# Performance work log

Hardware: AMD Instinct MI355X
Metric: run time of the kernel (lower is better)

The kernel has to match this reference:

```python
import math
import jax, jax.numpy as jnp
from jax import lax

D_MODEL = 1024
BATCH = 8
SEQ = 2048
DEPTH = 1
DEC_BATCH = 16
DEC_SEQ = 2048

N_META = 16
SSM_HEADS = 16
SSM_HEAD_DIM = 64
D_SSM = SSM_HEADS * SSM_HEAD_DIM
SSM_GROUPS = 2
HEADS_PER_GROUP = SSM_HEADS // SSM_GROUPS
D_STATE = 128
D_CONV = 5
D_CONV_CH = D_SSM + 2 * SSM_GROUPS * D_STATE
CHUNK = 128
META_PAD = CHUNK - N_META
MLA_HEADS = 8
QK_NOPE_DIM = 64
QK_ROPE_DIM = 32
V_HEAD_DIM = 64
Q_LORA_RANK = 384
KV_LORA_RANK = 256
D_ATTN = MLA_HEADS * V_HEAD_DIM
ROPE_THETA = 10000.0
Q_BLOCK = 128
D_MIX = D_SSM + D_ATTN
SPLIT_Z = D_SSM
SPLIT_XBC = SPLIT_Z + D_CONV_CH
SPLIT_DT = SPLIT_XBC + 2 * SSM_HEADS
SPLIT_CQ = SPLIT_DT + Q_LORA_RANK
SPLIT_CKV = SPLIT_CQ + KV_LORA_RANK
D_IN_PROJ = SPLIT_CKV + QK_ROPE_DIM
PEER_HEADS = 8
N_KEYS = 128
N_EXPERTS = N_KEYS * N_KEYS
PEER_TOPK = 16
D_KEY = 256
D_SUBKEY = D_KEY // 2
PEER_BLOCK = 256
DEEPNORM_ALPHA = (2.0 * DEPTH) ** 0.25
DEEPNORM_BETA = (8.0 * DEPTH) ** -0.25
EPS = 1e-5


def layer_norm(x, g, b):
    xf = x.astype(jnp.float32)
    mu = jnp.mean(xf, -1, keepdims=True)
    var = jnp.mean(jnp.square(xf - mu), -1, keepdims=True)
    return ((xf - mu) * lax.rsqrt(var + EPS) * g.astype(jnp.float32) + b.astype(jnp.float32)).astype(x.dtype)


def rms_norm(x, g):
    xf = x.astype(jnp.float32)
    ms = jnp.mean(jnp.square(xf), -1, keepdims=True)
    return (xf * lax.rsqrt(ms + EPS) * g.astype(jnp.float32)).astype(x.dtype)


def depthwise_conv(x, w, bias):
    c = x.shape[-1]
    y = lax.conv_general_dilated(x, w[:, None, :].astype(x.dtype), window_strides=(1,),
                                 padding=[(D_CONV // 2, D_CONV // 2)],
                                 dimension_numbers=("NWC", "WIO", "NWC"), feature_group_count=c)
    return y + bias.astype(x.dtype)


def segsum(a):
    t = a.shape[-1]
    cs = jnp.cumsum(a, -1)
    d = cs[..., :, None] - cs[..., None, :]
    mask = jnp.tril(jnp.ones((t, t), dtype=bool))
    return jnp.where(mask, d, -jnp.inf)


def ssd_chunked(xdt, da, bm, cm):
    b, lp = xdt.shape[:2]
    nc = lp // CHUNK
    x = xdt.reshape(b, nc, CHUNK, SSM_GROUPS, HEADS_PER_GROUP, SSM_HEAD_DIM)
    bc = bm.reshape(b, nc, CHUNK, SSM_GROUPS, D_STATE)
    cc = cm.reshape(b, nc, CHUNK, SSM_GROUPS, D_STATE)
    a = da.reshape(b, nc, CHUNK, SSM_GROUPS, HEADS_PER_GROUP).transpose(0, 3, 4, 1, 2)
    a_cs = jnp.cumsum(a, -1)
    lmat = jnp.exp(segsum(a))
    cb = jnp.einsum("bclgn,bcsgn->bcgls", cc, bc)
    y_diag = jnp.einsum("bcgls,bghcls,bcsghp->bclghp", cb, lmat, x)
    decay_states = jnp.exp(a_cs[..., -1:] - a_cs)
    states = jnp.einsum("bclgn,bghcl,bclghp->bcghpn", bc, decay_states, x)
    states = jnp.concatenate([jnp.zeros_like(states[:, :1]), states], axis=1)
    a_last = jnp.pad(a_cs[..., -1], ((0, 0), (0, 0), (0, 0), (1, 0)))
    chunk_decay = jnp.exp(segsum(a_last))
    new_states = jnp.einsum("bghzc,bcghpn->bzghpn", chunk_decay, states)
    prev_states = new_states[:, :-1]
    y_off = jnp.einsum("bclgn,bcghpn,bghcl->bclghp", cc, prev_states, jnp.exp(a_cs))
    return (y_diag + y_off).reshape(b, lp, SSM_GROUPS, HEADS_PER_GROUP, SSM_HEAD_DIM)


def rope_tables(pos):
    half = QK_ROPE_DIM // 2
    inv = ROPE_THETA ** (-jnp.arange(half, dtype=jnp.float32) / half)
    ang = pos[:, None] * inv[None, :]
    return jnp.cos(ang), jnp.sin(ang)


def apply_rope(x, cos, sin):
    x1, x2 = jnp.split(x, 2, axis=-1)
    return jnp.concatenate([x1 * cos - x2 * sin, x1 * sin + x2 * cos], -1).astype(x.dtype)


def block_attention(q_nope, q_rope, k_nope, k_rope, v):
    b, l, h, _ = q_nope.shape
    nb = -(-l // Q_BLOCK)
    pad = nb * Q_BLOCK - l

    def to_blocks(t):
        t = jnp.pad(t, ((0, 0), (0, pad), (0, 0), (0, 0)))
        return t.reshape(b, nb, Q_BLOCK, h, t.shape[-1]).transpose(1, 0, 2, 3, 4)

    scale = 1.0 / math.sqrt(QK_NOPE_DIM + QK_ROPE_DIM)

    def one_block(qb):
        qn, qr = qb
        s = jnp.einsum("bqhd,bkhd->bhqk", qn, k_nope) + jnp.einsum("bqhr,bkr->bhqk", qr, k_rope)
        pr = jax.nn.softmax(s.astype(jnp.float32) * scale, axis=-1)
        return jnp.einsum("bhqk,bkhd->bqhd", pr.astype(v.dtype), v)

    o = lax.map(one_block, (to_blocks(q_nope), to_blocks(q_rope)))
    return o.transpose(1, 0, 2, 3, 4).reshape(b, nb * Q_BLOCK, h, V_HEAD_DIM)[:, :l]


def pad_front(t):
    return jnp.pad(t, [(0, 0), (META_PAD, 0)] + [(0, 0)] * (t.ndim - 2))


def hybrid_mixer(h, pos, p):
    b, l, _ = h.shape
    proj = h @ p["w_in"]
    z = proj[..., :SPLIT_Z]
    xbc = proj[..., SPLIT_Z:SPLIT_XBC]
    dt_raw = proj[..., SPLIT_XBC:SPLIT_DT].astype(jnp.float32)
    c_q = proj[..., SPLIT_DT:SPLIT_CQ]
    c_kv = proj[..., SPLIT_CQ:SPLIT_CKV]
    k_rope = proj[..., SPLIT_CKV:]

    xbc = jax.nn.silu(depthwise_conv(xbc, p["conv_w"], p["conv_b"]))
    xs = xbc[..., :D_SSM].reshape(b, l, SSM_GROUPS, HEADS_PER_GROUP, SSM_HEAD_DIM)
    bm = xbc[..., D_SSM:D_SSM + SSM_GROUPS * D_STATE].reshape(b, l, SSM_GROUPS, D_STATE)
    cm = xbc[..., D_SSM + SSM_GROUPS * D_STATE:].reshape(b, l, SSM_GROUPS, D_STATE)
    gh = (SSM_GROUPS, HEADS_PER_GROUP)
    dt_f = jax.nn.softplus(dt_raw[..., :SSM_HEADS] + p["dt_bias_fwd"].astype(jnp.float32)).reshape(b, l, *gh)
    dt_b = jax.nn.softplus(dt_raw[..., SSM_HEADS:] + p["dt_bias_bwd"].astype(jnp.float32)).reshape(b, l, *gh)
    a_f = -jnp.exp(p["a_log_fwd"].astype(jnp.float32)).reshape(gh)
    a_b = -jnp.exp(p["a_log_bwd"].astype(jnp.float32)).reshape(gh)
    xs_p, bm_p, cm_p = pad_front(xs), pad_front(bm), pad_front(cm)
    dt_f_p, dt_b_p = pad_front(dt_f), pad_front(dt_b)
    y_f = ssd_chunked(xs_p * dt_f_p[..., None], dt_f_p * a_f, bm_p, cm_p)
    flip = lambda t: jnp.flip(t, axis=1)
    y_b = flip(ssd_chunked(flip(xs_p * dt_b_p[..., None]), flip(dt_b_p * a_b), flip(bm_p), flip(cm_p)))
    y = (y_f + y_b)[:, META_PAD:] + p["d_skip"].astype(jnp.float32).reshape(*gh, 1) * xs
    y = y.reshape(b, l, D_SSM).astype(h.dtype)
    y_ssm = rms_norm(y * jax.nn.silu(z), p["ssm_norm_g"])

    q = (rms_norm(c_q, p["q_norm_g"]) @ p["w_uq"]).reshape(b, l, MLA_HEADS, QK_NOPE_DIM + QK_ROPE_DIM)
    kv = (rms_norm(c_kv, p["kv_norm_g"]) @ p["w_ukv"]).reshape(b, l, MLA_HEADS, QK_NOPE_DIM + V_HEAD_DIM)
    cos, sin = rope_tables(pos)
    q_nope = q[..., :QK_NOPE_DIM]
    q_rope = apply_rope(q[..., QK_NOPE_DIM:], cos[:, None, :], sin[:, None, :])
    k_nope = kv[..., :QK_NOPE_DIM]
    v = kv[..., QK_NOPE_DIM:]
    k_rope = apply_rope(k_rope, cos, sin)
    o = block_attention(q_nope, q_rope, k_nope, k_rope, v).reshape(b, l, D_ATTN)
    y_attn = rms_norm(o.astype(h.dtype), p["attn_norm_g"])

    return jnp.concatenate([y_ssm, y_attn], axis=-1) @ p["w_out"]


def peer_ffn(h, p):
    b, l, d = h.shape
    t = b * l
    nblk = -(-t // PEER_BLOCK)
    xt = jnp.pad(h.reshape(t, d), ((0, nblk * PEER_BLOCK - t), (0, 0))).reshape(nblk, PEER_BLOCK, d)
    w_q, sub_keys, u_tab, v_tab = p["peer_w_query"], p["peer_sub_keys"], p["peer_u"], p["peer_v"]

    def block(xb):
        q = (xb @ w_q).reshape(PEER_BLOCK, PEER_HEADS, 2, D_SUBKEY)
        s1 = jnp.einsum("thd,hnd->thn", q[:, :, 0], sub_keys[0]).astype(jnp.float32)
        s2 = jnp.einsum("thd,hnd->thn", q[:, :, 1], sub_keys[1]).astype(jnp.float32)
        v1, i1 = lax.top_k(s1, PEER_TOPK)
        v2, i2 = lax.top_k(s2, PEER_TOPK)
        cand = (v1[..., :, None] + v2[..., None, :]).reshape(PEER_BLOCK, PEER_HEADS, PEER_TOPK * PEER_TOPK)
        cidx = (i1[..., :, None] * N_KEYS + i2[..., None, :]).reshape(PEER_BLOCK, PEER_HEADS, PEER_TOPK * PEER_TOPK)
        top_s, sel = lax.top_k(cand, PEER_TOPK)
        experts = jnp.take_along_axis(cidx, sel, axis=-1)
        g = jax.nn.softmax(top_s, axis=-1)
        u = jnp.take(u_tab, experts, axis=0)
        act = jax.nn.gelu(jnp.einsum("thkd,td->thk", u, xb).astype(jnp.float32), approximate=False)
        ve = jnp.take(v_tab, experts, axis=0)
        return jnp.einsum("thk,thkd->td", (g * act).astype(ve.dtype), ve)

    out = lax.map(block, xt).reshape(nblk * PEER_BLOCK, d)[:t]
    return out.reshape(b, l, d).astype(h.dtype)


def encode(x, meta_tokens, ln_in_g, ln_in_b, layer_params):
    b, s, _ = x.shape
    meta = jnp.broadcast_to(meta_tokens.astype(x.dtype)[None], (b, N_META, D_MODEL))
    h = layer_norm(jnp.concatenate([meta, x], axis=1), ln_in_g, ln_in_b)
    pos = jnp.arange(s + N_META, dtype=jnp.float32)
    for li in range(DEPTH):
        p = {k: w[li] for k, w in layer_params.items()}
        h = layer_norm(DEEPNORM_ALPHA * h + hybrid_mixer(h, pos, p), p["ln1_g"], p["ln1_b"])
        h = layer_norm(DEEPNORM_ALPHA * h + peer_ffn(h, p), p["ln2_g"], p["ln2_b"])
    return h[:, N_META:]


def setup_inputs(seed: int = 0) -> dict:
    key = jax.random.key(seed)
    ks = jax.random.split(key, 32)
    nrm = lambda k, shape, s: jax.random.normal(k, shape, jnp.float32) * s
    gain = lambda k, n: 1.0 + 0.02 * jax.random.normal(k, (DEPTH, n), jnp.float32)
    bias = lambda k, n: 0.02 * jax.random.normal(k, (DEPTH, n), jnp.float32)

    def dt_bias(k):
        dt = jnp.exp(jax.random.uniform(k, (DEPTH, SSM_HEADS), jnp.float32, math.log(1e-3), math.log(1e-1)))
        return dt + jnp.log(-jnp.expm1(-dt))

    return {
        "x_prompt": jax.random.normal(ks[0], (BATCH, SEQ, D_MODEL), jnp.float32),
        "x_sample": jax.random.normal(ks[1], (DEC_BATCH, DEC_SEQ, D_MODEL), jnp.float32),
# ... rest of the reference not shown
```

## Files before the change

kernel.hip:

```cpp
#include <hip/hip_runtime.h>
#include <hip/hip_cooperative_groups.h>
#include <cstdio>
#include <cstdint>
namespace cg = cooperative_groups;

typedef unsigned short bf16_t;
typedef short bf16x8 __attribute__((ext_vector_type(8)));
typedef float f32x4 __attribute__((ext_vector_type(4)));
typedef float f32x16 __attribute__((ext_vector_type(16)));
typedef unsigned u32x4 __attribute__((ext_vector_type(4)));
typedef unsigned u32x2 __attribute__((ext_vector_type(2)));

#define NTHREADS 512
#define LAS __attribute__((address_space(3)))
constexpr int DM = 1024;
constexpr int NSEQ = 24, SEQ = 2048, NMETA = 16, LSEQ = 2064;
constexpr int TX = NSEQ * SEQ;
constexpr int TM = TX + NMETA;
constexpr int TP = 49408;
constexpr int LP = 2176, NCH = 17, MPAD = 112;
constexpr int DINP = 3328;
constexpr float EPS = 1e-5f;
constexpr float ALPHA = 1.189207115002721f;
constexpr size_t LDS_BYTES = 160 * 1024;

struct Params {
  const float *x_prompt, *x_sample, *meta, *ln_in_g, *ln_in_b, *w_in, *conv_w, *conv_b,
      *dt_bias_f, *dt_bias_b, *a_log_f, *a_log_b, *d_skip, *ssm_norm_g, *q_norm_g, *w_uq, *kv_norm_g, *w_ukv,
      *attn_norm_g, *w_out, *ln1_g, *ln1_b, *peer_wq, *peer_sk, *peer_u, *peer_v, *ln2_g, *ln2_b;
  float* out;
  bf16_t *h0, *WinT, *WuqT, *WkT, *WvT, *WoutT, *WpT, *z, *xbc_raw, *rest, *cqn, *ckvn, *kr;
  float *dtv, *Pv, *Atot;
  bf16_t *XT, *Cm, *Bm, *BmT;
  bf16_t *q, *Kb, *vT, *o, *Y, *Yb2, *ycat, *h1;
  unsigned char *Uq, *Vq;
  unsigned char* h1q;
  float *su, *sv, *sx;
  bf16_t* pd;
  bf16_t* pre2;
  unsigned char* cq;
  float* csc;
  unsigned* bar;
  bf16_t* pre;
  unsigned short* experts;
  float* gates;
};

__device__ __forceinline__ int phase_tid() { int t = threadIdx.x; asm volatile("" : "+v"(t)); return t; }
__device__ __forceinline__ void lds_barrier() {
  asm volatile("s_waitcnt lgkmcnt(0)" ::: "memory");
  __builtin_amdgcn_s_barrier();
  asm volatile("" ::: "memory");
}
__device__ __forceinline__ float bf2f(bf16_t v) { return __uint_as_float(((unsigned)v) << 16); }
__device__ __forceinline__ float bflo(unsigned v) { return __uint_as_float(v << 16); }
__device__ __forceinline__ float bfhi(unsigned v) { return __uint_as_float(v & 0xffff0000u); }
typedef __bf16 bf16x2_t __attribute__((ext_vector_type(2)));
typedef float f32x2_t __attribute__((ext_vector_type(2)));
__device__ __forceinline__ unsigned pk_bf16(float lo, float hi) {
  f32x2_t f = {lo, hi};
  bf16x2_t b = __builtin_convertvector(f, bf16x2_t);
  return __builtin_bit_cast(unsigned, b);
}
__device__ __forceinline__ bf16_t f2bf(float f) { return (bf16_t)(pk_bf16(f, 0.f) & 0xffffu); }
__device__ __forceinline__ float wave_sum(float v) {
#pragma unroll
  for (int o = 32; o >= 1; o >>= 1) v += __shfl_xor(v, o);
  return v;
}
__device__ __forceinline__ float silu_f(float x) { return x * __builtin_amdgcn_rcpf(1.f + __expf(-x)); }
__device__ __forceinline__ int row_of(int seq, int pos) { return pos < NMETA ? TX + pos : seq * SEQ + pos - NMETA; }
__device__ __forceinline__ bf16x8 as_bf16x8(u32x4 v) { return __builtin_bit_cast(bf16x8, v); }

__device__ void transpose_convert(const float* in, bf16_t* out, int R, int C, int CP, char* smem) {
  float* tile = (float*)smem;
  const int tr = (R + 63) / 64, tc = (CP + 63) / 64;
  for (int t = blockIdx.x; t < tr * tc; t += gridDim.x) {
    const int r0 = (t / tc) * 64, c0 = (t % tc) * 64;
    __syncthreads();
    for (int i = phase_tid(); i < 4096; i += NTHREADS) {
      int r = i >> 6, c = i & 63;
      float v = 0.f;
      if (r0 + r < R && c0 + c < C) v = in[(size_t)(r0 + r) * C + c0 + c];
      tile[r * 65 + c] = v;
    }
    __syncthreads();
    for (int i = phase_tid(); i < 4096; i += NTHREADS) {
      int c = i >> 6, r = i & 63;
      if (r0 + r < R && c0 + c < CP) out[(size_t)(c0 + c) * R + r0 + r] = f2bf(tile[r * 65 + c]);
    }
  }
}

__device__ void fold_peer(const Params& p, char* smem) {
  float* wq_s = (float*)smem;
  float* sk_s = wq_s + 32 * 128;
  for (int item = blockIdx.x; item < 16 * 32; item += gridDim.x) {
    const int hj2 = item >> 5, k0 = (item & 31) * 32;
    const int h = hj2 >> 1, j = hj2 & 1;
    const float* skp = p.peer_sk + (size_t)(j * 8 + h) * 128 * 128;
    __syncthreads();
    for (int i = phase_tid(); i < 32 * 128; i += NTHREADS) {
      int k = i >> 7, d = i & 127;
      wq_s[i] = p.peer_wq[(size_t)(k0 + k) * 2048 + hj2 * 128 + d];
    }
    for (int i = phase_tid(); i < 128 * 128; i += NTHREADS) {
      int n = i >> 7, d = i & 127;
      sk_s[n * 129 + d] = skp[i];
    }
    __syncthreads();
    const int n = phase_tid() & 127, kq = phase_tid() >> 7;
    float acc[8];
#pragma unroll
    for (int i = 0; i < 8; ++i) acc[i] = 0.f;
    for (int d = 0; d < 128; ++d) {
      float s = sk_s[n * 129 + d];
#pragma unroll
      for (int i = 0; i < 8; ++i) acc[i] += wq_s[(kq * 8 + i) * 128 + d] * s;
    }
    u32x4 v;
    v[0] = pk_bf16(acc[0], acc[1]); v[1] = pk_bf16(acc[2], acc[3]);
    v[2] = pk_bf16(acc[4], acc[5]); v[3] = pk_bf16(acc[6], acc[7]);
    *(u32x4*)(p.WpT + (size_t)(hj2 * 128 + n) * 1024 + k0 + kq * 8) = v;
  }
}

__device__ void ln_in_phase(const Params& p) {
  const int lane = phase_tid() & 63, wid = phase_tid() >> 6;
  const int stride = gridDim.x * 8;
  auto src_of = [&](int row) -> const float* {
    return row < 8 * SEQ ? p.x_prompt + (size_t)row * DM : row < TX ? p.x_sample + (size_t)(row - 8 * SEQ) * DM : p.meta + (size_t)(row - TX) * DM;
  };
  int row = blockIdx.x * 8 + wid;
  f32x4 nx[4];
  if (row < TM) { const float* sp = src_of(row);
#pragma unroll
    for (int c = 0; c < 4; ++c) nx[c] = *(const f32x4*)(sp + c * 256 + lane * 4); }
  for (; row < TP; row += stride) {
    bf16_t* dst = p.h0 + (size_t)row * DM;
    if (row >= TM) {
      u32x4 zv = {0u, 0u, 0u, 0u};
      *(u32x4*)(dst + lane * 8) = zv; *(u32x4*)(dst + 512 + lane * 8) = zv;
      continue;
    }
    float v[16];
#pragma unroll
    for (int c = 0; c < 4; ++c)
#pragma unroll
      for (int j = 0; j < 4; ++j) v[c * 4 + j] = nx[c][j];
    if (row + stride < TM) { const float* sp = src_of(row + stride);
#pragma unroll
// ... 478 lines not shown
      const int i = tid + j * NTHREADS;
      if (i < 132 * 8) *(u32x4*)(raw + (i >> 3) * 64 + (i & 7) * 8) = rr_[j];
    }
    __syncthreads();
    if (item + (int)gridDim.x < NSEQ * NCH * 24) gload(item + gridDim.x);
    const int ch = tid & 63, l0 = (tid >> 6) * 16;
    const int gch = cb * 64 + ch;
    float w[5];
#pragma unroll
    for (int k = 0; k < 5; ++k) w[k] = p.conv_w[k * 1536 + gch];
    const float bias = p.conv_b[gch];
    float win[20];
#pragma unroll
    for (int i = 0; i < 20; ++i) win[i] = bf2f(raw[(l0 + i) * 64 + ch]);
    float o[16];
#pragma unroll
    for (int i = 0; i < 16; ++i) {
      float a = bias;
#pragma unroll
      for (int k = 0; k < 5; ++k) a += w[k] * win[i + k];
      int pos = c * 128 + l0 + i - MPAD;
      o[i] = (pos >= 0 && pos < LSEQ) ? silu_f(a) : 0.f;
    }
    u32x4 lo, hi;
    lo[0] = pk_bf16(o[0], o[1]); lo[1] = pk_bf16(o[2], o[3]); lo[2] = pk_bf16(o[4], o[5]); lo[3] = pk_bf16(o[6], o[7]);
    hi[0] = pk_bf16(o[8], o[9]); hi[1] = pk_bf16(o[10], o[11]); hi[2] = pk_bf16(o[12], o[13]); hi[3] = pk_bf16(o[14], o[15]);
    if (cb < 16) {
      bf16_t* d = p.XT + ((((size_t)seq * NCH + c) * 16 + cb) * 64 + ch) * 128 + l0;
      *(u32x4*)d = lo; *(u32x4*)(d + 8) = hi;
    } else if (cb < 20) {
      const int g = (cb - 16) >> 1, n = ((cb - 16) & 1) * 64 + ch;
      bf16_t* d = p.BmT + ((((size_t)seq * NCH + c) * 2 + g) * 128 + n) * 128 + l0;
      *(u32x4*)d = lo; *(u32x4*)(d + 8) = hi;
      bf16_t* d2 = p.Bm + ((size_t)seq * LP + c * 128 + l0) * 256 + g * 128 + n;
#pragma unroll
      for (int i = 0; i < 16; ++i) d2[(size_t)i * 256] = f2bf(o[i]);
    } else {
      const int g = (cb - 20) >> 1, n = ((cb - 20) & 1) * 64 + ch;
      bf16_t* d2 = p.Cm + ((size_t)seq * LP + c * 128 + l0) * 256 + g * 128 + n;
#pragma unroll
      for (int i = 0; i < 16; ++i) d2[(size_t)i * 256] = f2bf(o[i]);
    }
  }
}

__device__ void token_phase(const Params& p) {
  const int lane = phase_tid() & 63, wid = phase_tid() >> 6;
  for (int row = blockIdx.x * 8 + wid; row < TP; row += gridDim.x * 8) {
    if (row >= TM) {
      unsigned* dq = (unsigned*)(p.cqn + (size_t)row * 384) + lane * 3;
      dq[0] = 0u; dq[1] = 0u; dq[2] = 0u;
      *(u32x2*)(p.ckvn + (size_t)row * 256 + lane * 4) = (u32x2){0u, 0u};
      continue;
    }
    const bf16_t* src = p.rest + (size_t)row * 768;
    {
      const unsigned* s = (const unsigned*)(src + 32) + lane * 3;
      unsigned a0 = s[0], a1 = s[1], a2 = s[2];
      float v[6] = {bflo(a0), bfhi(a0), bflo(a1), bfhi(a1), bflo(a2), bfhi(a2)};
      float ss = 0.f;
#pragma unroll
      for (int j = 0; j < 6; ++j) ss += v[j] * v[j];
      const float r = rsqrtf(wave_sum(ss) * (1.f / 384.f) + EPS);
      const float* g = p.q_norm_g + lane * 6;
      unsigned* d = (unsigned*)(p.cqn + (size_t)row * 384) + lane * 3;
      d[0] = pk_bf16(v[0] * r * g[0], v[1] * r * g[1]);
      d[1] = pk_bf16(v[2] * r * g[2], v[3] * r * g[3]);
      d[2] = pk_bf16(v[4] * r * g[4], v[5] * r * g[5]);
    }
    {
      u32x2 a = *(const u32x2*)(src + 416 + lane * 4);
      float v[4] = {bflo(a[0]), bfhi(a[0]), bflo(a[1]), bfhi(a[1])};
      float ss = v[0] * v[0] + v[1] * v[1] + v[2] * v[2] + v[3] * v[3];
      const float r = rsqrtf(wave_sum(ss) * (1.f / 256.f) + EPS);
      const float* g = p.kv_norm_g + lane * 4;
      u32x2 w;
      w[0] = pk_bf16(v[0] * r * g[0], v[1] * r * g[1]); w[1] = pk_bf16(v[2] * r * g[2], v[3] * r * g[3]);
      *(u32x2*)(p.ckvn + (size_t)row * 256 + lane * 4) = w;
    }
    if (lane < 16) {
      const float pos = (float)(row < TX ? NMETA + (row & (SEQ - 1)) : row - TX);
      const float inv = exp2f(-(float)lane * (13.287712379549449f / 16.f));
      const float ang = pos * inv;
      float sn, cs; sincosf(ang, &sn, &cs);
      const float x1 = bf2f(src[672 + lane]), x2 = bf2f(src[688 + lane]);
      p.kr[(size_t)row * 32 + lane] = f2bf(x1 * cs - x2 * sn);
      p.kr[(size_t)row * 32 + 16 + lane] = f2bf(x1 * sn + x2 * cs);
    }
  }
}

__device__ void dt_phase(const Params& p) {
  const int lane = phase_tid() & 63, wid = phase_tid() >> 6;
  for (int item = blockIdx.x * 8 + wid; item < NSEQ * 2 * NCH; item += gridDim.x * 8) {
    const int c = item % NCH, dir = (item / NCH) & 1, seq = item / (NCH * 2);
    u32x4 raw[2][2];
#pragma unroll
    for (int j = 0; j < 2; ++j) {
      const int pos = c * 128 + lane * 2 + j - MPAD;
      raw[j][0] = (u32x4){0u, 0u, 0u, 0u}; raw[j][1] = raw[j][0];
      if (pos >= 0) {
        const bf16_t* src = p.rest + (size_t)row_of(seq, pos) * 768 + dir * 16;
        raw[j][0] = *(const u32x4*)src; raw[j][1] = *(const u32x4*)(src + 8);
      }
    }
    const float* biasp = dir ? p.dt_bias_b : p.dt_bias_f;
    const float* alogp = dir ? p.a_log_b : p.a_log_f;
#pragma unroll
    for (int h = 0; h < 16; ++h) {
      const float bias = biasp[h];
      const float a = -__expf(alogp[h]);
      float dt[2], da[2];
#pragma unroll
      for (int j = 0; j < 2; ++j) {
        const int pos = c * 128 + lane * 2 + j - MPAD;
        const unsigned w = raw[j][h >> 3][(h >> 1) & 3];
        const float x = ((h & 1) ? bfhi(w) : bflo(w)) + bias;
        const float v = pos >= 0 ? (x > 20.f ? x : log1pf(__expf(x))) : 0.f;
        dt[j] = v; da[j] = v * a;
      }
      const float s2 = da[0] + da[1];
      float incl = s2;
#pragma unroll
      for (int o = 1; o < 64; o <<= 1) { float t = __shfl_up(incl, o); if (lane >= o) incl += t; }
      const float excl = incl - s2;
      const float tot = __shfl(incl, 63);
      const size_t base = ((size_t)(seq * 2 + dir) * 16 + h) * LP + c * 128 + lane * 2;
      float P0, P1;
      if (dir == 0) { P0 = excl + da[0]; P1 = incl; } else { P0 = -excl; P1 = -(excl + da[0]); }
      *(float2*)(p.dtv + base) = make_float2(dt[0], dt[1]);
      *(float2*)(p.Pv + base) = make_float2(P0, P1);
      if (lane == 0) p.Atot[((size_t)(seq * 2 + dir) * 16 + h) * NCH + c] = tot;
    }
  }
}

__device__ __forceinline__ void xcd_group_map(int b, int& gg, int& j) { const int r = b & 7, k = b >> 3; j = k & 7; gg = (k >> 3) * 8 + r; }
constexpr int KS_STRIDE = 208, VS_STRIDE = 136;
constexpr int ATT_STAGE = 64 * KS_STRIDE + 64 * VS_STRIDE;
constexpr int ATT_QOFF = 2 * ATT_STAGE;
static_assert(ATT_QOFF + 512 * KS_STRIDE <= 160 * 1024 - 64, "attn lds");
__device__ void attn_phase(const Params& p, char* smem) {
  const int tid = phase_tid(), lane = tid & 63, wid = tid >> 6;
  const int r32 = lane & 31, hh = lane >> 5;
  for (int item0 = blockIdx.x; item0 < NSEQ * 8 * 4; item0 += gridDim.x) {
    int item = item0;
    if (gridDim.x == 256) { int gg, j; xcd_group_map(blockIdx.x, gg, j); item = ((item0 >> 8) * 64 + gg * 2 + (j >> 2)) * 4 + (j & 3); }
    const int qb = item & 3, h = (item >> 2) & 7, seq = item >> 5;
    const float qscale = 0.10206207261596575f * 1.4426950408889634f;
    lds_barrier();
    {
      const int qi = qb * 512 + tid;
      const bf16_t* qp = p.q + ((size_t)seq * SEQ + qi) * 768 + h * 96;
      char* dst = smem + ATT_QOFF + tid * KS_STRIDE;
      const float pos = (float)(NMETA + qi);
      u32x4 v[12];
#pragma unroll
      for (int i = 0; i < 12; ++i) v[i] = *(const u32x4*)(qp + i * 8);
#pragma unroll
      for (int i = 0; i < 8; ++i) {
        u32x4 w;
#pragma unroll
        for (int j = 0; j < 4; ++j) w[j] = pk_bf16(bflo(v[i][j]) * qscale, bfhi(v[i][j]) * qscale);
        *(u32x4*)(dst + i * 16) = w;
      }
#pragma unroll
      for (int i = 0; i < 2; ++i) {
        u32x4 w1, w2;
#pragma unroll
        for (int j = 0; j < 4; ++j) {
          float o1[2], o2[2];
#pragma unroll
          for (int e = 0; e < 2; ++e) {
            const int k = 8 * i + 2 * j + e;
            const float x1 = e ? bfhi(v[8 + i][j]) : bflo(v[8 + i][j]), x2 = e ? bfhi(v[10 + i][j]) : bflo(v[10 + i][j]);
            const float inv = exp2f(-(float)k * (13.287712379549449f / 16.f));
            float sn, cs; sincosf(pos * inv, &sn, &cs);
            o1[e] = (x1 * cs - x2 * sn) * qscale; o2[e] = (x1 * sn + x2 * cs) * qscale;
          }
          w1[j] = pk_bf16(o1[0], o1[1]); w2[j] = pk_bf16(o2[0], o2[1]);
        }
        *(u32x4*)(dst + 128 + i * 16) = w1; *(u32x4*)(dst + 160 + i * 16) = w2;
      }
    }
    f32x16 oacc[2][2];
#pragma unroll
    for (int i = 0; i < 16; ++i) { oacc[0][0][i] = 0.f; oacc[0][1][i] = 0.f; oacc[1][0][i] = 0.f; oacc[1][1][i] = 0.f; }
    float m_run[2] = {-1e30f, -1e30f}, l_run[2] = {0.f, 0.f};

    u32x4 rk, rkr, rv;
    const bf16_t* vTb = p.vT + (size_t)(h * 64) * TP;
    auto gload = [&](int kt) {
      const u32x4 zero = {0u, 0u, 0u, 0u};
      if (kt < 32) {
        { int key = tid >> 3, ch = tid & 7;
          rk = *(const u32x4*)(p.Kb + ((size_t)seq * SEQ + kt * 64 + key) * 512 + h * 64 + ch * 8); }
        if (tid < 256) { int key = tid >> 2, ch = tid & 3;
          rkr = *(const u32x4*)(p.kr + ((size_t)seq * SEQ + kt * 64 + key) * 32 + ch * 8); }
        { int dv = tid >> 3, ch = tid & 7;
          rv = *(const u32x4*)(vTb + (size_t)dv * TP + seq * SEQ + kt * 64 + ch * 8); }
      } else {
        { int key = tid >> 3, ch = tid & 7;
          rk = key < 16 ? *(const u32x4*)(p.Kb + (size_t)(TX + key) * 512 + h * 64 + ch * 8) : zero; }
        if (tid < 256) { int key = tid >> 2, ch = tid & 3;
          rkr = key < 16 ? *(const u32x4*)(p.kr + (size_t)(TX + key) * 32 + ch * 8) : zero; }
        { int dv = tid >> 3, ch = tid & 7;
          rv = ch < 2 ? *(const u32x4*)(vTb + (size_t)dv * TP + TX + ch * 8) : zero; }
      }
    };
    auto sstore = [&](int st) {
      char* ks = smem + st * ATT_STAGE; char* vs = ks + 64 * KS_STRIDE;
      { int key = tid >> 3, ch = tid & 7; *(u32x4*)(ks + key * KS_STRIDE + ch * 16) = rk; }
      if (tid < 256) { int key = tid >> 2, ch = tid & 3; *(u32x4*)(ks + key * KS_STRIDE + 128 + ch * 16) = rkr; }
      { int dv = tid >> 3, ch = tid & 7; char* d = vs + dv * VS_STRIDE + ch * 16;
        *(u32x2*)d = (u32x2){rv[0], rv[1]}; *(u32x2*)(d + 8) = (u32x2){rv[2], rv[3]}; }
    };
    gload(0); sstore(0);
    lds_barrier();
    const char* qrow = smem + ATT_QOFF + (wid * 64 + r32) * KS_STRIDE + hh * 16;
    for (int kt = 0; kt < 33; ++kt) {
      const int cur = kt & 1;
      if (kt + 1 < 33) gload(kt + 1);
      const char* ks_ = smem + cur * ATT_STAGE; const char* vs_ = ks_ + 64 * KS_STRIDE;
      f32x16 sacc[2][2];
#pragma unroll
      for (int t2 = 0; t2 < 2; ++t2)
#pragma unroll
        for (int i = 0; i < 16; ++i) { sacc[0][t2][i] = 0.f; sacc[1][t2][i] = 0.f; }
#pragma unroll
      for (int ks = 0; ks < 6; ++ks) {
        const bf16x8 q0 = *(const bf16x8*)(qrow + ks * 32);
        const bf16x8 q1 = *(const bf16x8*)(qrow + 32 * KS_STRIDE + ks * 32);
#pragma unroll
        for (int t2 = 0; t2 < 2; ++t2) {
          const bf16x8 kf = *(const bf16x8*)(ks_ + (t2 * 32 + r32) * KS_STRIDE + ks * 32 + hh * 16);
          sacc[0][t2] = __builtin_amdgcn_mfma_f32_32x32x16_bf16(kf, q0, sacc[0][t2], 0, 0, 0);
          sacc[1][t2] = __builtin_amdgcn_mfma_f32_32x32x16_bf16(kf, q1, sacc[1][t2], 0, 0, 0);
        }
      }
      if (kt == 32) {
#pragma unroll
        for (int g = 0; g < 2; ++g)
#pragma unroll
          for (int t2 = 0; t2 < 2; ++t2)
#pragma unroll
            for (int i = 0; i < 16; ++i) {
              int kk = t2 * 32 + (i & 3) + 8 * (i >> 2) + 4 * hh;
              if (kk >= 16) sacc[g][t2][i] = -1e30f;
            }
      }
#pragma unroll
      for (int g = 0; g < 2; ++g) {
        float mx = sacc[g][0][0];
#pragma unroll
        for (int t2 = 0; t2 < 2; ++t2)
#pragma unroll
          for (int i = 0; i < 16; ++i) mx = fmaxf(mx, sacc[g][t2][i]);
        mx = fmaxf(mx, __shfl_xor(mx, 32));
        const float m_new = fmaxf(m_run[g], mx);
        const float alpha = __builtin_amdgcn_exp2f(m_run[g] - m_new);
        m_run[g] = m_new;
        float ps = 0.f;
#pragma unroll
        for (int t2 = 0; t2 < 2; ++t2)
#pragma unroll
          for (int i = 0; i < 16; ++i) { float e = __builtin_amdgcn_exp2f(sacc[g][t2][i] - m_new); sacc[g][t2][i] = e; ps += e; }
        l_run[g] = l_run[g] * alpha + ps;
        if (__any(alpha != 1.f)) {
#pragma unroll
          for (int i = 0; i < 16; ++i) { oacc[g][0][i] *= alpha; oacc[g][1][i] *= alpha; }
        }
      }
#pragma unroll
      for (int t2 = 0; t2 < 2; ++t2)
#pragma unroll
        for (int s2 = 0; s2 < 2; ++s2) {
          bf16x8 pf[2];
#pragma unroll
          for (int g = 0; g < 2; ++g) {
            u32x4 pw;
#pragma unroll
            for (int j = 0; j < 4; ++j) pw[j] = pk_bf16(sacc[g][t2][s2 * 8 + 2 * j], sacc[g][t2][s2 * 8 + 2 * j + 1]);
            pf[g] = as_bf16x8(pw);
          }
          const int kbase = t2 * 32 + s2 * 16 + 4 * hh;
#pragma unroll
          for (int dvt = 0; dvt < 2; ++dvt) {
            const char* vp = vs_ + (dvt * 32 + r32) * VS_STRIDE + kbase * 2;
            u32x2 a2 = *(const u32x2*)vp, b2 = *(const u32x2*)(vp + 16);
            bf16x8 vf = as_bf16x8((u32x4){a2[0], a2[1], b2[0], b2[1]});
            oacc[0][dvt] = __builtin_amdgcn_mfma_f32_32x32x16_bf16(vf, pf[0], oacc[0][dvt], 0, 0, 0);
            oacc[1][dvt] = __builtin_amdgcn_mfma_f32_32x32x16_bf16(vf, pf[1], oacc[1][dvt], 0, 0, 0);
          }
        }
      if (kt + 1 < 33) sstore(cur ^ 1);
      lds_barrier();
    }
#pragma unroll
    for (int g = 0; g < 2; ++g) {
      const float l_tot = l_run[g] + __shfl_xor(l_run[g], 32);
      const float inv = __builtin_amdgcn_rcpf(l_tot);
      const int qi = qb * 512 + wid * 64 + g * 32 + r32;
      bf16_t* op = p.o + ((size_t)seq * SEQ + qi) * 512 + h * 64;
#pragma unroll
      for (int dvt = 0; dvt < 2; ++dvt)
#pragma unroll
        for (int g4 = 0; g4 < 4; ++g4) {
          u32x2 w;
          w[0] = pk_bf16(oacc[g][dvt][g4 * 4 + 0] * inv, oacc[g][dvt][g4 * 4 + 1] * inv);
          w[1] = pk_bf16(oacc[g][dvt][g4 * 4 + 2] * inv, oacc[g][dvt][g4 * 4 + 3] * inv);
          *(u32x2*)(op + dvt * 32 + g4 * 8 + hh * 4) = w;
        }
    }
  }
  lds_barrier();
}

constexpr int SS_ROW = 272;
constexpr int SS_XT = 264;

constexpr int DG_CC = 0, DG_BC = 128 * SS_ROW, DG_XT = 2 * 128 * SS_ROW, DG_AR = DG_XT + 2 * 64 * SS_XT, DG_BW = DG_AR + 2 * 2048, DG_LDS = DG_BW + 8 * 512;
static_assert(DG_LDS <= 150 * 1024, "diag lds");
__device__ void ssd_diag_phase(const Params& p, char* smem) {
  const int tid = phase_tid(), lane = tid & 63, wid = tid >> 6;
  const int r32 = lane & 31, hh = lane >> 5;
  const int pt = wid & 1, lt = wid >> 1;
  const int l = lt * 32 + r32;
  for (int item = blockIdx.x; item < NSEQ * 16 * 2; item += gridDim.x) {
    const int g = item & 1, c = 1 + ((item >> 1) & 15), seq = item >> 5;
    u32x4 rx[2]; float ra = 0.f;
    auto gload_head = [&](int h) {
      const bf16_t* xt = p.XT + (((size_t)seq * NCH + c) * 16 + h) * 64 * 128;
#pragma unroll
      for (int i = 0; i < 2; ++i) { int id = tid + i * 512; int r = id >> 4, k = id & 15;
        rx[i] = *(const u32x4*)(xt + (size_t)r * 128 + k * 8); }
      const int arr = tid >> 7, idx = tid & 127, dir = arr & 1;
      const float* src = (arr < 2 ? p.Pv : p.dtv) + ((size_t)(seq * 2 + dir) * 16 + h) * LP + c * 128 + idx;
      ra = *src;
    };
    auto sstore_head = [&](int buf) {
#pragma unroll
      for (int i = 0; i < 2; ++i) { int id = tid + i * 512; int r = id >> 4, k = id & 15;
        char* d = smem + DG_XT + buf * 64 * SS_XT + r * SS_XT + k * 16;
        *(u32x2*)d = (u32x2){rx[i][0], rx[i][1]}; *(u32x2*)(d + 8) = (u32x2){rx[i][2], rx[i][3]}; }
      ((float*)(smem + DG_AR + buf * 2048))[tid] = ra;
    };
    lds_barrier();
    {
      const bf16_t* cm = p.Cm + ((size_t)seq * LP + c * 128) * 256 + g * 128;
      const bf16_t* bm = p.Bm + ((size_t)seq * LP + c * 128) * 256 + g * 128;
      u32x4 rc[4], rb[4];
#pragma unroll
      for (int i = 0; i < 4; ++i) { int id = tid + i * 512; int r = id >> 4, k = id & 15;
        rc[i] = *(const u32x4*)(cm + (size_t)r * 256 + k * 8); rb[i] = *(const u32x4*)(bm + (size_t)r * 256 + k * 8); }
      gload_head(g * 8);
#pragma unroll
      for (int i = 0; i < 4; ++i) { int id = tid + i * 512; int r = id >> 4, k = id & 15;
        *(u32x4*)(smem + DG_CC + r * SS_ROW + k * 16) = rc[i]; *(u32x4*)(smem + DG_BC + r * SS_ROW + k * 16) = rb[i]; }
      sstore_head(0);
    }
    lds_barrier();
    f32x16 xacc[4];
#pragma unroll
    for (int st = 0; st < 4; ++st) {
#pragma unroll
      for (int i = 0; i < 16; ++i) xacc[st][i] = 0.f;
#pragma unroll
      for (int ks = 0; ks < 8; ++ks) {
        bf16x8 bfg = *(const bf16x8*)(smem + DG_BC + (st * 32 + r32) * SS_ROW + ks * 32 + hh * 16);
        bf16x8 cfk = *(const bf16x8*)(smem + DG_CC + l * SS_ROW + ks * 32 + hh * 16);
        xacc[st] = __builtin_amdgcn_mfma_f32_32x32x16_bf16(bfg, cfk, xacc[st], 0, 0, 0);
      }
    }
    for (int h8 = 0; h8 < 8; ++h8) {
      const int h = g * 8 + h8, buf = h8 & 1;
      if (h8 + 1 < 8) gload_head(h + 1);
      const char* xtb = smem + DG_XT + buf * 64 * SS_XT;
      const float* Pf = (const float*)(smem + DG_AR + buf * 2048);
      const float* Pb = Pf + 128; const float* Df = Pf + 256; const float* Db = Pf + 384;
      const float Pfl = Pf[l], Pbl = Pb[l];
      float* bw = (float*)(smem + DG_BW + wid * 512);
      const float PrefF = Pf[lt * 32], PrefB = Pb[lt * 32 + 31];
      const float af = __expf(Pfl - PrefF), ab = __expf(Pbl - PrefB);
#pragma unroll
      for (int r = 0; r < 2; ++r) {
        const int sx = lane + 64 * r;
        float bv = 0.f;
        if (sx < lt * 32) bv = Df[sx] * __expf(PrefF - Pf[sx]);
        else if (sx >= (lt + 1) * 32) bv = Db[sx] * __expf(PrefB - Pb[sx]);
        bw[sx] = bv;
      }
      asm volatile("s_waitcnt lgkmcnt(0)" ::: "memory");
      f32x16 yacc;
// ... 853 lines not shown
```

Baseline: 2.955 ms.

## Restructure MLA attention: 256-query blocks, register-resident Q, lazy softmax rescale

```diff
diff --git a/kernel.hip b/kernel.hip
--- a/kernel.hip
+++ b/kernel.hip
@@ -67,6 +67,10 @@
 #pragma unroll
   for (int o = 32; o >= 1; o >>= 1) v += __shfl_xor(v, o);
   return v;
+}
+__device__ __forceinline__ void fast_sincos(float ang, float& sn, float& cs) {
+  const float r = __builtin_amdgcn_fractf(ang * 0.15915494309189535f);
+  sn = __builtin_amdgcn_sinf(r); cs = __builtin_amdgcn_cosf(r);
 }
 __device__ __forceinline__ float silu_f(float x) { return x * __builtin_amdgcn_rcpf(1.f + __expf(-x)); }
 __device__ __forceinline__ int row_of(int seq, int pos) { return pos < NMETA ? TX + pos : seq * SEQ + pos - NMETA; }
@@ -711,7 +715,7 @@
       const float pos = (float)(row < TX ? NMETA + (row & (SEQ - 1)) : row - TX);
       const float inv = exp2f(-(float)lane * (13.287712379549449f / 16.f));
       const float ang = pos * inv;
-      float sn, cs; sincosf(ang, &sn, &cs);
+      float sn, cs; fast_sincos(ang, sn, cs);
       const float x1 = bf2f(src[672 + lane]), x2 = bf2f(src[688 + lane]);
       p.kr[(size_t)row * 32 + lane] = f2bf(x1 * cs - x2 * sn);
       p.kr[(size_t)row * 32 + 16 + lane] = f2bf(x1 * sn + x2 * cs);
@@ -767,55 +771,50 @@
 __device__ __forceinline__ void xcd_group_map(int b, int& gg, int& j) { const int r = b & 7, k = b >> 3; j = k & 7; gg = (k >> 3) * 8 + r; }
 constexpr int KS_STRIDE = 208, VS_STRIDE = 136;
 constexpr int ATT_STAGE = 64 * KS_STRIDE + 64 * VS_STRIDE;
-constexpr int ATT_QOFF = 2 * ATT_STAGE;
-static_assert(ATT_QOFF + 512 * KS_STRIDE <= 160 * 1024 - 64, "attn lds");
+static_assert(2 * ATT_STAGE <= 160 * 1024 - 64, "attn lds");
 __device__ void attn_phase(const Params& p, char* smem) {
   const int tid = phase_tid(), lane = tid & 63, wid = tid >> 6;
   const int r32 = lane & 31, hh = lane >> 5;
-  for (int item0 = blockIdx.x; item0 < NSEQ * 8 * 4; item0 += gridDim.x) {
+  for (int item0 = blockIdx.x; item0 < NSEQ * 8 * 8; item0 += gridDim.x) {
     int item = item0;
-    if (gridDim.x == 256) { int gg, j; xcd_group_map(blockIdx.x, gg, j); item = ((item0 >> 8) * 64 + gg * 2 + (j >> 2)) * 4 + (j & 3); }
-    const int qb = item & 3, h = (item >> 2) & 7, seq = item >> 5;
+    if (gridDim.x == 256) { int gg, j; xcd_group_map(blockIdx.x, gg, j); item = ((item0 >> 8) * 32 + gg) * 8 + j; }
+    const int qb = item & 7, h = (item >> 3) & 7, seq = item >> 6;
     const float qscale = 0.10206207261596575f * 1.4426950408889634f;
-    lds_barrier();
+    bf16x8 qf[6];
     {
-      const int qi = qb * 512 + tid;
-      const bf16_t* qp = p.q + ((size_t)seq * SEQ + qi) * 768 + h * 96;
-      char* dst = smem + ATT_QOFF + tid * KS_STRIDE;
+      const int qi = qb * 256 + wid * 32 + r32;
+      const bf16_t* qp = p.q + ((size_t)seq * SEQ + qi) * 768 + h * 96 + hh * 8;
       const float pos = (float)(NMETA + qi);
-      u32x4 v[12];
-#pragma unroll
-      for (int i = 0; i < 12; ++i) v[i] = *(const u32x4*)(qp + i * 8);
-#pragma unroll
-      for (int i = 0; i < 8; ++i) {
+      u32x4 v[6];
+#pragma unroll
+      for (int i = 0; i < 6; ++i) v[i] = *(const u32x4*)(qp + i * 16);
+#pragma unroll
+      for (int i = 0; i < 4; ++i) {
         u32x4 w;
 #pragma unroll
         for (int j = 0; j < 4; ++j) w[j] = pk_bf16(bflo(v[i][j]) * qscale, bfhi(v[i][j]) * qscale);
-        *(u32x4*)(dst + i * 16) = w;
-      }
-#pragma unroll
-      for (int i = 0; i < 2; ++i) {
-        u32x4 w1, w2;
-#pragma unroll
-        for (int j = 0; j < 4; ++j) {
-          float o1[2], o2[2];
-#pragma unroll
-          for (int e = 0; e < 2; ++e) {
-            const int k = 8 * i + 2 * j + e;
-            const float x1 = e ? bfhi(v[8 + i][j]) : bflo(v[8 + i][j]), x2 = e ? bfhi(v[10 + i][j]) : bflo(v[10 + i][j]);
-            const float inv = exp2f(-(float)k * (13.287712379549449f / 16.f));
-            float sn, cs; sincosf(pos * inv, &sn, &cs);
-            o1[e] = (x1 * cs - x2 * sn) * qscale; o2[e] = (x1 * sn + x2 * cs) * qscale;
-          }
-          w1[j] = pk_bf16(o1[0], o1[1]); w2[j] = pk_bf16(o2[0], o2[1]);
+        qf[i] = as_bf16x8(w);
+      }
+      u32x4 w1, w2;
+#pragma unroll
+      for (int j = 0; j < 4; ++j) {
+        float o1[2], o2[2];
+#pragma unroll
+        for (int e = 0; e < 2; ++e) {
+          const int k = 8 * hh + 2 * j + e;
+          const float x1 = e ? bfhi(v[4][j]) : bflo(v[4][j]), x2 = e ? bfhi(v[5][j]) : bflo(v[5][j]);
+          const float inv = exp2f(-(float)k * (13.287712379549449f / 16.f));
+          float sn, cs; fast_sincos(pos * inv, sn, cs);
+          o1[e] = (x1 * cs - x2 * sn) * qscale; o2[e] = (x1 * sn + x2 * cs) * qscale;
         }
-        *(u32x4*)(dst + 128 + i * 16) = w1; *(u32x4*)(dst + 160 + i * 16) = w2;
-      }
-    }
-    f32x16 oacc[2][2];
-#pragma unroll
-    for (int i = 0; i < 16; ++i) { oacc[0][0][i] = 0.f; oacc[0][1][i] = 0.f; oacc[1][0][i] = 0.f; oacc[1][1][i] = 0.f; }
-    float m_run[2] = {-1e30f, -1e30f}, l_run[2] = {0.f, 0.f};
+        w1[j] = pk_bf16(o1[0], o1[1]); w2[j] = pk_bf16(o2[0], o2[1]);
+      }
+      qf[4] = as_bf16x8(w1); qf[5] = as_bf16x8(w2);
+    }
+    f32x16 oacc[2], negm;
+#pragma unroll
+    for (int i = 0; i < 16; ++i) { oacc[0][i] = 0.f; oacc[1][i] = 0.f; negm[i] = 0.f; }
+    float l_run = 0.f;
 
     u32x4 rk, rkr, rv;
     const bf16_t* vTb = p.vT + (size_t)(h * 64) * TP;
@@ -844,100 +843,100 @@
       { int dv = tid >> 3, ch = tid & 7; char* d = vs + dv * VS_STRIDE + ch * 16;
         *(u32x2*)d = (u32x2){rv[0], rv[1]}; *(u32x2*)(d + 8) = (u32x2){rv[2], rv[3]}; }
     };
+    lds_barrier();
     gload(0); sstore(0);
     lds_barrier();
-    const char* qrow = smem + ATT_QOFF + (wid * 64 + r32) * KS_STRIDE + hh * 16;
     for (int kt = 0; kt < 33; ++kt) {
       const int cur = kt & 1;
       if (kt + 1 < 33) gload(kt + 1);
       const char* ks_ = smem + cur * ATT_STAGE; const char* vs_ = ks_ + 64 * KS_STRIDE;
-      f32x16 sacc[2][2];
+      f32x16 sacc[2];
+      bf16x8 kfr[6][2];
+#pragma unroll
+      for (int ks = 0; ks < 6; ++ks)
+#pragma unroll
+        for (int t2 = 0; t2 < 2; ++t2) kfr[ks][t2] = *(const bf16x8*)(ks_ + (t2 * 32 + r32) * KS_STRIDE + ks * 32 + hh * 16);
+      __builtin_amdgcn_sched_barrier(0);
+#pragma unroll
+      for (int ks = 0; ks < 6; ++ks)
+#pragma unroll
+        for (int t2 = 0; t2 < 2; ++t2)
+          sacc[t2] = __builtin_amdgcn_mfma_f32_32x32x16_bf16(kfr[ks][t2], qf[ks], ks == 0 ? negm : sacc[t2], 0, 0, 0);
+      __builtin_amdgcn_sched_barrier(0);
+      u32x2 vfa[2][2][2], vfb[2][2][2];
 #pragma unroll
       for (int t2 = 0; t2 < 2; ++t2)
 #pragma unroll
-        for (int i = 0; i < 16; ++i) { sacc[0][t2][i] = 0.f; sacc[1][t2][i] = 0.f; }
-#pragma unroll
-      for (int ks = 0; ks < 6; ++ks) {
-        const bf16x8 q0 = *(const bf16x8*)(qrow + ks * 32);
-        const bf16x8 q1 = *(const bf16x8*)(qrow + 32 * KS_STRIDE + ks * 32);
-#pragma unroll
-        for (int t2 = 0; t2 < 2; ++t2) {
-          const bf16x8 kf = *(const bf16x8*)(ks_ + (t2 * 32 + r32) * KS_STRIDE + ks * 32 + hh * 16);
-          sacc[0][t2] = __builtin_amdgcn_mfma_f32_32x32x16_bf16(kf, q0, sacc[0][t2], 0, 0, 0);
-          sacc[1][t2] = __builtin_amdgcn_mfma_f32_32x32x16_bf16(kf, q1, sacc[1][t2], 0, 0, 0);
+        for (int s2 = 0; s2 < 2; ++s2)
+#pragma unroll
+          for (int dvt = 0; dvt < 2; ++dvt) {
+            const char* vp = vs_ + (dvt * 32 + r32) * VS_STRIDE + (t2 * 32 + s2 * 16 + 4 * hh) * 2;
+            vfa[t2][s2][dvt] = *(const u32x2*)vp; vfb[t2][s2][dvt] = *(const u32x2*)(vp + 16);
+          }
+      __builtin_amdgcn_sched_barrier(0);
+      if (kt == 32) {
+#pragma unroll
+        for (int t2 = 0; t2 < 2; ++t2)
+#pragma unroll
+          for (int i = 0; i < 16; ++i) {
+            int kk = t2 * 32 + (i & 3) + 8 * (i >> 2) + 4 * hh;
+            if (kk >= 16) sacc[t2][i] = -1e30f;
+          }
+      }
+      {
+        float mx = sacc[0][0];
+#pragma unroll
+        for (int t2 = 0; t2 < 2; ++t2)
+#pragma unroll
+          for (int i = 0; i < 16; ++i) mx = fmaxf(mx, sacc[t2][i]);
+        mx = fmaxf(mx, __shfl_xor(mx, 32));
+        if (kt == 0 || __any(mx > 8.f)) {
+          const float d = kt == 0 ? mx : fmaxf(mx, 0.f);
+          const float alpha = kt == 0 ? 1.f : __builtin_amdgcn_exp2f(-d);
+#pragma unroll
+          for (int i = 0; i < 16; ++i) {
+            sacc[0][i] -= d; sacc[1][i] -= d; negm[i] -= d;
+            oacc[0][i] *= alpha; oacc[1][i] *= alpha;
+          }
+          l_run *= alpha;
         }
-      }
-      if (kt == 32) {
-#pragma unroll
-        for (int g = 0; g < 2; ++g)
-#pragma unroll
-          for (int t2 = 0; t2 < 2; ++t2)
-#pragma unroll
-            for (int i = 0; i < 16; ++i) {
-              int kk = t2 * 32 + (i & 3) + 8 * (i >> 2) + 4 * hh;
-              if (kk >= 16) sacc[g][t2][i] = -1e30f;
-            }
-      }
-#pragma unroll
-      for (int g = 0; g < 2; ++g) {
-        float mx = sacc[g][0][0];
+        float ps = 0.f;
 #pragma unroll
         for (int t2 = 0; t2 < 2; ++t2)
 #pragma unroll
-          for (int i = 0; i < 16; ++i) mx = fmaxf(mx, sacc[g][t2][i]);
-        mx = fmaxf(mx, __shfl_xor(mx, 32));
-        const float m_new = fmaxf(m_run[g], mx);
-        const float alpha = __builtin_amdgcn_exp2f(m_run[g] - m_new);
-        m_run[g] = m_new;
-        float ps = 0.f;
-#pragma unroll
-        for (int t2 = 0; t2 < 2; ++t2)
-#pragma unroll
-          for (int i = 0; i < 16; ++i) { float e = __builtin_amdgcn_exp2f(sacc[g][t2][i] - m_new); sacc[g][t2][i] = e; ps += e; }
-        l_run[g] = l_run[g] * alpha + ps;
-        if (__any(alpha != 1.f)) {
-#pragma unroll
-          for (int i = 0; i < 16; ++i) { oacc[g][0][i] *= alpha; oacc[g][1][i] *= alpha; }
-        }
+          for (int i = 0; i < 16; ++i) { float e = __builtin_amdgcn_exp2f(sacc[t2][i]); sacc[t2][i] = e; ps += e; }
+        l_run += ps;
       }
 #pragma unroll
       for (int t2 = 0; t2 < 2; ++t2)
 #pragma unroll
         for (int s2 = 0; s2 < 2; ++s2) {
-          bf16x8 pf[2];
-#pragma unroll
-          for (int g = 0; g < 2; ++g) {
-            u32x4 pw;
-#pragma unroll
-            for (int j = 0; j < 4; ++j) pw[j] = pk_bf16(sacc[g][t2][s2 * 8 + 2 * j], sacc[g][t2][s2 * 8 + 2 * j + 1]);
-            pf[g] = as_bf16x8(pw);
-          }
-          const int kbase = t2 * 32 + s2 * 16 + 4 * hh;
+          u32x4 pw;
+#pragma unroll
+          for (int j = 0; j < 4; ++j) pw[j] = pk_bf16(sacc[t2][s2 * 8 + 2 * j], sacc[t2][s2 * 8 + 2 * j + 1]);
+          const bf16x8 pf = as_bf16x8(pw);
 #pragma unroll
           for (int dvt = 0; dvt < 2; ++dvt) {
-            const char* vp = vs_ + (dvt * 32 + r32) * VS_STRIDE + kbase * 2;
-            u32x2 a2 = *(const u32x2*)vp, b2 = *(const u32x2*)(vp + 16);
+            const u32x2 a2 = vfa[t2][s2][dvt], b2 = vfb[t2][s2][dvt];
             bf16x8 vf = as_bf16x8((u32x4){a2[0], a2[1], b2[0], b2[1]});
-            oacc[0][dvt] = __builtin_amdgcn_mfma_f32_32x32x16_bf16(vf, pf[0], oacc[0][dvt], 0, 0, 0);
-            oacc[1][dvt] = __builtin_amdgcn_mfma_f32_32x32x16_bf16(vf, pf[1], oacc[1][dvt], 0, 0, 0);
+            oacc[dvt] = __builtin_amdgcn_mfma_f32_32x32x16_bf16(vf, pf, oacc[dvt], 0, 0, 0);
           }
         }
       if (kt + 1 < 33) sstore(cur ^ 1);
       lds_barrier();
     }
-#pragma unroll
-    for (int g = 0; g < 2; ++g) {
-      const float l_tot = l_run[g] + __shfl_xor(l_run[g], 32);
+    {
+      const float l_tot = l_run + __shfl_xor(l_run, 32);
       const float inv = __builtin_amdgcn_rcpf(l_tot);
-      const int qi = qb * 512 + wid * 64 + g * 32 + r32;
+      const int qi = qb * 256 + wid * 32 + r32;
       bf16_t* op = p.o + ((size_t)seq * SEQ + qi) * 512 + h * 64;
 #pragma unroll
       for (int dvt = 0; dvt < 2; ++dvt)
 #pragma unroll
         for (int g4 = 0; g4 < 4; ++g4) {
           u32x2 w;
-          w[0] = pk_bf16(oacc[g][dvt][g4 * 4 + 0] * inv, oacc[g][dvt][g4 * 4 + 1] * inv);
-          w[1] = pk_bf16(oacc[g][dvt][g4 * 4 + 2] * inv, oacc[g][dvt][g4 * 4 + 3] * inv);
+          w[0] = pk_bf16(oacc[dvt][g4 * 4 + 0] * inv, oacc[dvt][g4 * 4 + 1] * inv);
+          w[1] = pk_bf16(oacc[dvt][g4 * 4 + 2] * inv, oacc[dvt][g4 * 4 + 3] * inv);
           *(u32x2*)(op + dvt * 32 + g4 * 8 + hh * 4) = w;
         }
     }
```

Measured after the change: 2.942 ms. No clear change (-0.4%).
